# Optimization experiments

Hardware: AMD Instinct MI355X
Metric: run time of the kernel (lower is better)

## Reference

```python
import math
import jax, jax.numpy as jnp
from jax import lax
import numpy as np

D_MODEL = 1024
BATCH = 2
SEQ = 8192
DEPTH = 1

SSD_EXPAND = 2
D_INNER = SSD_EXPAND * D_MODEL
SSD_HEAD_DIM = 64
SSD_HEADS = D_INNER // SSD_HEAD_DIM
SSD_GROUPS = 4
D_STATE = 128
CONV_WIDTH = 4
SSD_CHUNK = 128
D_XBC = D_INNER + 2 * SSD_GROUPS * D_STATE
DIFF_HEADS = 8
DIFF_HEAD_DIM = 64
DIFF_V_DIM = 2 * DIFF_HEAD_DIM
DIFF_QK = DIFF_HEADS * 2 * DIFF_HEAD_DIM
DIFF_V = DIFF_HEADS * DIFF_V_DIM
Q_BLOCK = 128
MEM_LEN = 256
MEM_HEADS = 4
MEM_HEAD_DIM = D_MODEL // MEM_HEADS
PEER_HEADS = 8
PEER_N_KEYS = 128
PEER_N_EXPERTS = PEER_N_KEYS * PEER_N_KEYS
PEER_D_KEY = 256
PEER_HALF = PEER_D_KEY // 2
PEER_TOPK = 16
PEER_BLOCK = 128
ALPHA = (2 * DEPTH) ** 0.25
BETA = (8 * DEPTH) ** -0.25
LN_EPS = 1e-5
RMS_EPS = 1e-5
D_IN_PROJ = D_INNER + D_XBC + SSD_HEADS + 2 * DIFF_QK + DIFF_V + 2 * D_MODEL


def _split_cols(h):
    sizes = (D_INNER, D_XBC, SSD_HEADS, DIFF_QK, DIFF_QK, DIFF_V, D_MODEL, D_MODEL)
    offs = np.cumsum(sizes)[:-1].tolist()
    return jnp.split(h, offs, axis=-1)


def layer_norm(x, g, b):
    xf = x.astype(jnp.float32)
    mu = jnp.mean(xf, axis=-1, keepdims=True)
    var = jnp.mean(jnp.square(xf - mu), axis=-1, keepdims=True)
    return ((xf - mu) * lax.rsqrt(var + LN_EPS) * g + b).astype(x.dtype)


def rms_norm(x, w):
    xf = x.astype(jnp.float32)
    xf = xf * lax.rsqrt(jnp.mean(jnp.square(xf), axis=-1, keepdims=True) + RMS_EPS)
    return (xf * w).astype(x.dtype)


def causal_dwconv(x, w, b):
    y = lax.conv_general_dilated(
        x, w[:, None, :], window_strides=(1,), padding=[(CONV_WIDTH - 1, 0)],
        dimension_numbers=("NWC", "WIO", "NWC"), feature_group_count=x.shape[-1])
    return y + b


def ssd_chunked(X, dtA, Bm, Cm):
    b, l, h, p = X.shape
    g, n = Bm.shape[2], Bm.shape[3]
    e = h // g
    c = l // SSD_CHUNK
    L = SSD_CHUNK
    X = X.reshape(b, c, L, g, e, p)
    A = dtA.astype(jnp.float32).reshape(b, c, L, g, e)
    Bm = Bm.reshape(b, c, L, g, n)
    Cm = Cm.reshape(b, c, L, g, n)
    Acs = jnp.cumsum(A, axis=2)
    AcsT = jnp.moveaxis(Acs, 2, -1)
    seg = AcsT[..., :, None] - AcsT[..., None, :]
    tril = jnp.tril(jnp.ones((L, L), dtype=bool))
    decay = jnp.exp(jnp.where(tril, seg, -jnp.inf))
    CB = jnp.einsum("bclgn,bcsgn->bcgls", Cm, Bm)
    M = CB[:, :, :, None] * decay
    y_diag = jnp.einsum("bcgels,bcsgep->bclgep", M, X)
    decay_states = jnp.exp(Acs[:, :, -1:] - Acs)
    states = jnp.einsum("bclgn,bclgep->bcgepn", Bm, X * decay_states[..., None])
    chunk_decay = jnp.exp(Acs[:, :, -1])

    def step(h_prev, inp):
        st, dec = inp
        return h_prev * dec[..., None, None] + st, h_prev

    h0 = jnp.zeros_like(states[:, 0])
    _, prev = lax.scan(step, h0, (jnp.moveaxis(states, 1, 0), jnp.moveaxis(chunk_decay, 1, 0)))
    prev = jnp.moveaxis(prev, 0, 1)
    y_off = jnp.einsum("bclgn,bcgepn->bclgep", Cm, prev) * jnp.exp(Acs)[..., None]
    return (y_diag + y_off).reshape(b, l, h, p)


def mamba2_branch(z, xbc, dt_raw, conv_w, conv_b, dt_bias, a_log, d_skip, norm_w):
    bsz, seq, _ = z.shape
    xbc = jax.nn.silu(causal_dwconv(xbc, conv_w, conv_b))
    xs, bm, cm = jnp.split(xbc, [D_INNER, D_INNER + SSD_GROUPS * D_STATE], axis=-1)
    dt = jax.nn.softplus(dt_raw.astype(jnp.float32) + dt_bias.astype(jnp.float32))
    a = -jnp.exp(a_log.astype(jnp.float32))
    xh = xs.reshape(bsz, seq, SSD_HEADS, SSD_HEAD_DIM)
    y = ssd_chunked(xh * dt[..., None], dt * a,
                    bm.reshape(bsz, seq, SSD_GROUPS, D_STATE),
                    cm.reshape(bsz, seq, SSD_GROUPS, D_STATE))
    y = y + d_skip[:, None] * xh
    y = y.reshape(bsz, seq, D_INNER) * jax.nn.silu(z)
    yg = y.astype(jnp.float32).reshape(bsz, seq, SSD_GROUPS, D_INNER // SSD_GROUPS)
    yg = yg * lax.rsqrt(jnp.mean(jnp.square(yg), axis=-1, keepdims=True) + RMS_EPS)
    return (yg.reshape(bsz, seq, D_INNER) * norm_w).astype(z.dtype)


def diff_attention(q, k, v, lam, lambda_init, subln_w):
    bsz, seq, _ = q.shape
    nb = seq // Q_BLOCK
    qb = q.reshape(bsz, nb, Q_BLOCK, DIFF_HEADS, 2, DIFF_HEAD_DIM).transpose(1, 0, 3, 4, 2, 5)
    qb = qb * (DIFF_HEAD_DIM ** -0.5)
    kt = k.reshape(bsz, seq, DIFF_HEADS, 2, DIFF_HEAD_DIM).transpose(0, 2, 3, 1, 4)
    vt = v.reshape(bsz, seq, DIFF_HEADS, DIFF_V_DIM).transpose(0, 2, 1, 3)
    key_pos = jnp.arange(seq)

    def one_block(args):
        qblk, blk = args
        s = jnp.einsum("bhmqd,bhmkd->bhmqk", qblk, kt).astype(jnp.float32)
        q_pos = blk * Q_BLOCK + jnp.arange(Q_BLOCK)
        s = jnp.where(key_pos[None, :] <= q_pos[:, None], s, -jnp.inf)
        p = jax.nn.softmax(s, axis=-1)
        att = p[:, :, 0] - lam * p[:, :, 1]
        return jnp.einsum("bhqk,bhkv->bhqv", att.astype(vt.dtype), vt)

    o = lax.map(one_block, (qb, jnp.arange(nb)))
    o = o.transpose(1, 0, 3, 2, 4).reshape(bsz, seq, DIFF_HEADS, DIFF_V_DIM)
    o = rms_norm(o, subln_w) * (1.0 - lambda_init)
    return o.reshape(bsz, seq, DIFF_V)


def memory_cross_attention(x, mem, wq, wk, wv, wo):
    bsz, seq, _ = x.shape
    m = mem.shape[1]
    q = (x @ wq).reshape(bsz, seq, MEM_HEADS, MEM_HEAD_DIM)
    k = (mem @ wk).reshape(bsz, m, MEM_HEADS, MEM_HEAD_DIM)
    v = (mem @ wv).reshape(bsz, m, MEM_HEADS, MEM_HEAD_DIM)
    s = jnp.einsum("bshd,bmhd->bhsm", q, k).astype(jnp.float32) * (MEM_HEAD_DIM ** -0.5)
    p = jax.nn.softmax(s, axis=-1).astype(x.dtype)
    o = jnp.einsum("bhsm,bmhd->bshd", p, v).reshape(bsz, seq, D_MODEL)
    return o @ wo


def peer_ffn(x, wq, sub_keys, peer_u, peer_v):
    bsz, seq, _ = x.shape
    q = (x @ wq).reshape(bsz, seq, PEER_HEADS, 2, PEER_HALF)
    s = jnp.einsum("bshtd,htkd->bshtk", q, sub_keys).astype(jnp.float32)
    top_s, top_i = lax.top_k(s, PEER_TOPK)
    cand_s = (top_s[..., 0, :, None] + top_s[..., 1, None, :]).reshape(bsz, seq, PEER_HEADS, PEER_TOPK * PEER_TOPK)
    cand_i = (top_i[..., 0, :, None] * PEER_N_KEYS + top_i[..., 1, None, :]).reshape(bsz, seq, PEER_HEADS, PEER_TOPK * PEER_TOPK)
    best_s, best_j = lax.top_k(cand_s, PEER_TOPK)
    idx = jnp.take_along_axis(cand_i, best_j, axis=-1)
    gate = jax.nn.softmax(best_s, axis=-1).astype(x.dtype)
    nb = seq // PEER_BLOCK

    def blockify(t):
        return t.reshape(bsz, nb, PEER_BLOCK, *t.shape[2:]).swapaxes(0, 1)

    def one_block(args):
        xb, ib, gb = args
        u = jnp.take(peer_u, ib, axis=0)
        hid = jnp.einsum("bqhkd,bqd->bqhk", u, xb)
        w = gb * jax.nn.gelu(hid, approximate=False)
        vv = jnp.take(peer_v, ib, axis=0)
        return jnp.einsum("bqhk,bqhkd->bqd", w, vv)

    y = lax.map(one_block, (blockify(x), blockify(idx), blockify(gate)))
    return y.swapaxes(0, 1).reshape(bsz, seq, D_MODEL)


def setup_inputs(seed: int = 0) -> dict:
    key = jax.random.key(seed)
    ks = iter(jax.random.split(key, 40))

    def nrm(shape, std):
        return jax.random.normal(next(ks), shape, jnp.float32) * std

    def near_one(shape):
        return 1.0 + 0.01 * jax.random.normal(next(ks), shape, jnp.float32)

    dt0 = jnp.exp(jax.random.uniform(next(ks), (DEPTH, SSD_HEADS), jnp.float32,
                                     math.log(1e-3), math.log(1e-1)))
    dt_bias = dt0 + jnp.log(-jnp.expm1(-dt0))
    a_log = jnp.log(jax.random.uniform(next(ks), (DEPTH, SSD_HEADS), jnp.float32, 1.0, 16.0))
    return {
        "x": nrm((BATCH, SEQ, D_MODEL), 1.0),
        "mem": nrm((BATCH, MEM_LEN, D_MODEL), 1.0),
        "w_in": nrm((DEPTH, D_MODEL, D_IN_PROJ), D_MODEL ** -0.5),
        "conv_w": nrm((DEPTH, CONV_WIDTH, D_XBC), CONV_WIDTH ** -0.5),
        "conv_b": nrm((DEPTH, D_XBC), 0.01),
        "dt_bias": dt_bias,
        "a_log": a_log,
        "d_skip": near_one((DEPTH, SSD_HEADS)),
        "ssd_norm_w": near_one((DEPTH, D_INNER)),
        "w_ssd_br": nrm((DEPTH, D_INNER, D_MODEL), D_INNER ** -0.5),
        "lam_q": nrm((DEPTH, 2, DIFF_HEAD_DIM), 0.1),
        "lam_k": nrm((DEPTH, 2, DIFF_HEAD_DIM), 0.1),
        "subln_w": near_one((DEPTH, DIFF_V_DIM)),
        "w_diff_br": nrm((DEPTH, DIFF_V, D_MODEL), DIFF_V ** -0.5),
        "gate_bias": nrm((DEPTH, 2, D_MODEL), 0.01),
        "w_o": nrm((DEPTH, D_MODEL, D_MODEL), BETA * D_MODEL ** -0.5),
        "ln1_g": near_one((DEPTH, D_MODEL)),
        "ln1_b": nrm((DEPTH, D_MODEL), 0.01),
        "w_cq": nrm((DEPTH, D_MODEL, D_MODEL), D_MODEL ** -0.5),
        "w_ck": nrm((DEPTH, D_MODEL, D_MODEL), D_MODEL ** -0.5),
        "w_cv": nrm((DEPTH, D_MODEL, D_MODEL), D_MODEL ** -0.5),
        "w_co": nrm((DEPTH, D_MODEL, D_MODEL), BETA * D_MODEL ** -0.5),
        "ln2_g": near_one((DEPTH, D_MODEL)),
        "ln2_b": nrm((DEPTH, D_MODEL), 0.01),
        "w_pq": nrm((DEPTH, D_MODEL, PEER_HEADS * PEER_D_KEY), D_MODEL ** -0.5),
        "sub_keys": nrm((DEPTH, PEER_HEADS, 2, PEER_N_KEYS, PEER_HALF), PEER_HALF ** -0.5),
        "peer_u": nrm((DEPTH, PEER_N_EXPERTS, D_MODEL), D_MODEL ** -0.5),
        "peer_v": nrm((DEPTH, PEER_N_EXPERTS, D_MODEL), BETA * PEER_HEADS ** -0.5),
        "ln3_g": near_one((DEPTH, D_MODEL)),
# ... rest of the reference not shown
```

## Files before the change

kernel.hip:

```cpp
#include <hip/hip_runtime.h>
#include <hip/hip_cooperative_groups.h>
namespace cg = cooperative_groups;
#include <cstdio>
#include <cstdint>
#include <cmath>
#include <type_traits>

typedef unsigned short bf16_t;
typedef float f32x4 __attribute__((ext_vector_type(4)));
typedef unsigned u32x4 __attribute__((ext_vector_type(4)));
typedef unsigned u32x2 __attribute__((ext_vector_type(2)));

constexpr int D = 1024, BATCH = 2, SEQ = 8192, M = BATCH * SEQ;
constexpr int DI = 2048, NH = 32, HP = 64, NG = 4, DS = 128, DXBC = 3072;
constexpr int AH = 8, AD = 64, AV = 128;
constexpr int MEML = 256, MH = 4, MHD = 256;
constexpr int PH = 8, PK = 128, PDK = 256, PHALF = 128, PTOP = 16;
constexpr int NIN = 10272, NINP = 10240;
constexpr float ALPHA = 1.189207115002721f;
constexpr float LOG2E = 1.4426950408889634f;
constexpr float QSCALE = 0.125f * LOG2E;
constexpr float CQSCALE = 0.0625f * LOG2E;
constexpr float LAMBDA_INIT = 0.2f;
constexpr int HC_Z = 0, HC_XBC = 2048, HC_Q = 5120, HC_K = 6144, HC_V = 7168, HC_GS = 8192, HC_GA = 9216, HP_ = NINP;
// ... 142 lines not shown
#pragma unroll
                for (int n = 0; n < 2; ++n) acc[a][b][m][n] = (f32x4){0.f, 0.f, 0.f, 0.f};
    bf16x8 At[4][2], B0[2][2], B1[2][2];
    const char* cA = (const char*)g.A + (size_t)cur.pm * tstepA; const char* cB = (const char*)g.Bt + (size_t)cur.pn * tstepB;
    PG8_STAGE(PG8_SB(0, 0), cB, voffB); PG8_STAGE(PG8_SB(0, 1), cB + hstepB, voffB); PG8_STAGE(PG8_SA(0, 0), cA, voffA); PG8_STAGE(PG8_SA(0, 1), cA + hstepA, voffA);
    if (wr == 1) PG8_BAR;
    PG8_WAIT_V(2); PG8_BAR;
    PG8_STAGE(PG8_SB(1, 0), cB + kstep, voffB); PG8_STAGE(PG8_SA(1, 0), cA + kstep, voffA); PG8_STAGE(PG8_SB(1, 1), cB + hstepB + kstep, voffB);
    PG8_WAIT_V(6); PG8_BAR;
    for (;;) {
        const bool has_next = S.next(ui + 1, nxt);
        const char* nA = has_next ? (const char*)g.A + (size_t)nxt.pm * tstepA : cA; const char* nB = has_next ? (const char*)g.Bt + (size_t)nxt.pn * tstepB : cB;
        for (int t = 0; t < nt; t += 2) {
            const bool last = (t == nt - 2);
            const char* a1 = cA + (size_t)(t + 1) * kstep;
            const char* a2 = last ? nA : cA + (size_t)(t + 2) * kstep; const char* b2 = last ? nB : cB + (size_t)(t + 2) * kstep;
            const char* a3 = a2 + kstep; const char* b3 = b2 + kstep;
            PG8_LDB(B0, 0, 0); PG8_LDB(B1, 0, 1); PG8_SCHED; PG8_LDA(At, 0, 0); PG8_STAGE(PG8_SA(1, 1), a1 + hstepA, voffA);
            PG8_WAIT_V(8); PG8_WAIT_L(0); PG8_BAR; PG8_MMA(0, 0, At, B0); PG8_MMA(0, 1, At, B1); PG8_BAR; PG8_SCHED;
            PG8_LDA(At, 0, 1); PG8_STAGE(PG8_SB(0, 0), b2, voffB); PG8_STAGE(PG8_SB(0, 1), b2 + hstepB, voffB); PG8_STAGE(PG8_SA(0, 0), a2, voffA);
            PG8_WAIT_V(8); PG8_WAIT_L(0); PG8_BAR; PG8_MMA(1, 0, At, B0); PG8_MMA(1, 1, At, B1); PG8_BAR; PG8_SCHED;
            PG8_LDB(B0, 1, 0); PG8_LDB(B1, 1, 1); PG8_SCHED; PG8_LDA(At, 1, 0); PG8_STAGE(PG8_SA(0, 1), a2 + hstepA, voffA);
            PG8_WAIT_V(8); PG8_WAIT_L(0); PG8_BAR; PG8_MMA(0, 0, At, B0); PG8_MMA(0, 1, At, B1); PG8_BAR; PG8_SCHED;
            PG8_LDA(At, 1, 1); PG8_STAGE(PG8_SB(1, 0), b3, voffB); PG8_STAGE(PG8_SB(1, 1), b3 + hstepB, voffB); PG8_STAGE(PG8_SA(1, 0), a3, voffA);
            PG8_WAIT_V(8); PG8_WAIT_L(0); PG8_BAR; PG8_MMA(1, 0, At, B0); PG8_MMA(1, 1, At, B1); PG8_BAR; PG8_SCHED;
        }
        if constexpr (ALIGN_EPI) { if (wr == 0) PG8_BAR; }
        E(acc, cur, wr, wc, fr, fq);
        if (!has_next) break;
#pragma unroll
        for (int a = 0; a < 2; ++a)
#pragma unroll
            for (int b = 0; b < 2; ++b)
#pragma unroll
                for (int m = 0; m < 4; ++m)
#pragma unroll
                    for (int n = 0; n < 2; ++n) acc[a][b][m][n] = (f32x4){0.f, 0.f, 0.f, 0.f};
        cur = nxt; cA = nA; cB = nB; ++ui;
        if constexpr (ALIGN_EPI) { if (wr == 1) PG8_BAR; }
    }
    PG8_WAIT_V(0);
    if constexpr (!ALIGN_EPI) { if (wr == 0) PG8_BAR; }
    PG8_BAR;
#undef PG8_SA
#undef PG8_SB
#undef PG8_STAGE
#undef PG8_LDA
#undef PG8_LDB
#undef PG8_MMA
#undef PG8_WAIT_V
#undef PG8_WAIT_L
#undef PG8_BAR
#undef PG8_SCHED
}
}
constexpr int LDS_BYTES = 148480;
namespace dattn {
#define DA_LAS __attribute__((address_space(3)))
typedef short bf16x8 __attribute__((ext_vector_type(8)));
typedef short s16x4 __attribute__((ext_vector_type(4)));
typedef float f32x16 __attribute__((ext_vector_type(16)));
constexpr int KP = 272, VP = 320, KBUF = 64 * KP, VBUF = 64 * VP, BUF = KBUF + VBUF, XOFF = 2 * BUF, LDS_NEED = XOFF + 65536;
static_assert(LDS_NEED <= 147456, "attention LDS");
__device__ __forceinline__ unsigned cvtpk(float lo, float hi) { typedef float f2 __attribute__((ext_vector_type(2))); typedef __bf16 b2 __attribute__((ext_vector_type(2))); f2 v = {lo, hi}; b2 b = __builtin_convertvector(v, b2); return __builtin_bit_cast(unsigned, b); }
__device__ __forceinline__ s16x4 vtr(const DA_LAS unsigned char* p) { typedef short v4i16_t __attribute__((ext_vector_type(4))); return __builtin_bit_cast(s16x4, __builtin_amdgcn_ds_read_tr16_b64_v4i16((DA_LAS v4i16_t*)p)); }
template <bool STORE = true> __device__ __forceinline__ void unit(DA_LAS unsigned char* lds, bf16_t* Hb, int h, int qb, const float* __restrict__ subln_w, float lam) {
    const int tid = opaque_tid(), lane = tid & 63, w = __builtin_amdgcn_readfirstlane(tid >> 6), mp = w >> 2, rb = w & 3, c32 = lane & 31, hh = lane >> 5;
    const int qrow = 128 * qb + 32 * rb + c32;
    bf16x8 qf[4];
    { const bf16_t* qp = Hb + (size_t)qrow * HP_ + HC_Q + h * 128 + 64 * mp + 8 * hh;
#pragma unroll
      for (int s = 0; s < 4; ++s) qf[s] = *(const bf16x8*)(qp + 16 * s); }
    const int srow = tid >> 4, sch = tid & 15;
    const bf16_t* kg = Hb + HC_K + h * 128 + sch * 8; const bf16_t* vg = Hb + HC_V + h * 128 + sch * 8;
    const int nt = 2 * qb + 2;
    u32x4 kr[2], vr[2];
#define DA_LOAD(t) do { _Pragma("unroll") for (int j = 0; j < 2; ++j) { const size_t ro = (size_t)(64 * (t) + srow + 32 * j) * HP_; kr[j] = *(const u32x4*)(kg + ro); vr[j] = *(const u32x4*)(vg + ro); } } while (0)
#define DA_WRITE(buf) do { _Pragma("unroll") for (int j = 0; j < 2; ++j) { *(DA_LAS u32x4*)(lds + (buf) * BUF + (srow + 32 * j) * KP + sch * 16) = kr[j]; *(DA_LAS u32x4*)(lds + (buf) * BUF + KBUF + (srow + 32 * j) * VP + sch * 16) = vr[j]; } } while (0)
    DA_LOAD(0); DA_WRITE(0);
    __syncthreads();
    f32x16 oT[4];
#pragma unroll
    for (int i = 0; i < 4; ++i) oT[i] = (f32x16){0.f, 0.f, 0.f, 0.f, 0.f, 0.f, 0.f, 0.f, 0.f, 0.f, 0.f, 0.f, 0.f, 0.f, 0.f, 0.f};
    float mrow = -INFINITY, lrow = 0.f;
    const int koff = c32 * KP + (64 * mp + 8 * hh) * 2;
    const int voff = KBUF + (4 * hh + ((lane & 15) >> 2)) * VP + (16 * ((lane >> 4) & 1) + 4 * (lane & 3)) * 2;
    for (int t = 0; t < nt; ++t) {
        const int cur = t & 1;
        if (t + 1 < nt) DA_LOAD(t + 1);
        if (!(t == nt - 1 && rb <= 1)) {
            const DA_LAS unsigned char* kb = lds + cur * BUF + koff;
            f32x16 s0 = (f32x16){0.f, 0.f, 0.f, 0.f, 0.f, 0.f, 0.f, 0.f, 0.f, 0.f, 0.f, 0.f, 0.f, 0.f, 0.f, 0.f}, s1 = s0;
            bf16x8 kf0[4], kf1[4];
#pragma unroll
            for (int s = 0; s < 4; ++s) { kf0[s] = *(const DA_LAS bf16x8*)(kb + s * 32); kf1[s] = *(const DA_LAS bf16x8*)(kb + 32 * KP + s * 32); }
            __builtin_amdgcn_s_setprio(1);
#pragma unroll
            for (int s = 0; s < 4; ++s) {
                s0 = __builtin_amdgcn_mfma_f32_32x32x16_bf16(kf0[s], qf[s], s0, 0, 0, 0);
                s1 = __builtin_amdgcn_mfma_f32_32x32x16_bf16(kf1[s], qf[s], s1, 0, 0, 0);
            }
            __builtin_amdgcn_s_setprio(0);
            if (t >= nt - 2) {
                const int k0 = 64 * t + 4 * hh;
#pragma unroll
                for (int r = 0; r < 16; ++r) { const int key = k0 + (r & 3) + 8 * (r >> 2); if (key > qrow) s0[r] = -INFINITY; if (key + 32 > qrow) s1[r] = -INFINITY; }
            }
            float mx = fmaxf(s0[0], s1[0]);
#pragma unroll
            for (int r = 1; r < 16; ++r) mx = fmaxf(mx, fmaxf(s0[r], s1[r]));
            mx = fmaxf(mx, __shfl_xor(mx, 32));
            if (__any(mx > mrow + 8.f)) {
                const float mnew = fmaxf(mrow, mx), alpha = __builtin_amdgcn_exp2f(mrow - mnew);
                mrow = mnew; lrow *= alpha;
#pragma unroll
                for (int i = 0; i < 4; ++i)
#pragma unroll
                    for (int r = 0; r < 16; ++r) oT[i][r] *= alpha;
            }
            float ps = 0.f;
#pragma unroll
            for (int r = 0; r < 16; ++r) { s0[r] = __builtin_amdgcn_exp2f(s0[r] - mrow); s1[r] = __builtin_amdgcn_exp2f(s1[r] - mrow); ps += s0[r] + s1[r]; }
            lrow += ps;
            bf16x8 pf[2][2];
#pragma unroll
            for (int s = 0; s < 2; ++s) {
                u32x4 a, b;
                a.x = cvtpk(s0[8 * s], s0[8 * s + 1]); a.y = cvtpk(s0[8 * s + 2], s0[8 * s + 3]); a.z = cvtpk(s0[8 * s + 4], s0[8 * s + 5]); a.w = cvtpk(s0[8 * s + 6], s0[8 * s + 7]);
                b.x = cvtpk(s1[8 * s], s1[8 * s + 1]); b.y = cvtpk(s1[8 * s + 2], s1[8 * s + 3]); b.z = cvtpk(s1[8 * s + 4], s1[8 * s + 5]); b.w = cvtpk(s1[8 * s + 6], s1[8 * s + 7]);
                pf[0][s] = __builtin_bit_cast(bf16x8, a); pf[1][s] = __builtin_bit_cast(bf16x8, b);
            }
            const DA_LAS unsigned char* vb = lds + cur * BUF + voff;
#define DA_LDV(dst, db) do { _Pragma("unroll") for (int i_ = 0; i_ < 4; ++i_) { const s16x4 lo_ = vtr(vb + (16 * i_) * VP + (db) * 64), hi_ = vtr(vb + (16 * i_ + 8) * VP + (db) * 64); \
                dst[i_] = (bf16x8){lo_[0], lo_[1], lo_[2], lo_[3], hi_[0], hi_[1], hi_[2], hi_[3]}; } } while (0)
#define DA_MM(src, db) do { _Pragma("unroll") for (int i_ = 0; i_ < 4; ++i_) oT[db] = __builtin_amdgcn_mfma_f32_32x32x16_bf16(src[i_], pf[i_ >> 1][i_ & 1], oT[db], 0, 0, 0); } while (0)
            bf16x8 va[4], vq[4];
            DA_LDV(va, 0);
            DA_LDV(vq, 1); __builtin_amdgcn_s_setprio(1); DA_MM(va, 0); __builtin_amdgcn_s_setprio(0);
            DA_LDV(va, 2); __builtin_amdgcn_s_setprio(1); DA_MM(vq, 1); __builtin_amdgcn_s_setprio(0);
            DA_LDV(vq, 3); __builtin_amdgcn_s_setprio(1); DA_MM(va, 2); __builtin_amdgcn_s_setprio(0);
            __builtin_amdgcn_s_setprio(1); DA_MM(vq, 3);
#undef DA_LDV
#undef DA_MM
            __builtin_amdgcn_s_setprio(0);
        }
        if (t + 1 < nt) DA_WRITE(cur ^ 1);
        __syncthreads();
    }
#undef DA_LOAD
#undef DA_WRITE
    const float inv = 1.f / (lrow + __shfl_xor(lrow, 32));
    DA_LAS float* X = (DA_LAS float*)(lds + XOFF) + rb * 4096 + lane;
    if (mp == 1) {
#pragma unroll
        for (int i = 0; i < 4; ++i)
#pragma unroll
            for (int r = 0; r < 16; ++r) X[(i * 16 + r) * 64] = oT[i][r] * inv;
    }
    __syncthreads();
    if (mp == 0) {
        float ss = 0.f;
#pragma unroll
        for (int i = 0; i < 4; ++i)
#pragma unroll
            for (int r = 0; r < 16; ++r) { const float o = oT[i][r] * inv - lam * X[(i * 16 + r) * 64]; oT[i][r] = o; ss += o * o; }
        ss += __shfl_xor(ss, 32);
        const float rr = rsqrtf(ss * (1.f / 128.f) + 1e-5f) * (1.f - LAMBDA_INIT);
        bf16_t* op = Hb + (size_t)qrow * HP_ + HC_Q + h * 128 + 4 * hh;
#pragma unroll
        for (int i = 0; i < 4; ++i)
#pragma unroll
            for (int g = 0; g < 4; ++g) { const int d0 = 32 * i + 8 * g; const f32x4 sw = *(const f32x4*)(subln_w + d0 + 4 * hh);
                uint2 o; o.x = pk2(oT[i][4 * g] * rr * sw.x, oT[i][4 * g + 1] * rr * sw.y); o.y = pk2(oT[i][4 * g + 2] * rr * sw.z, oT[i][4 * g + 3] * rr * sw.w);
                if (STORE || o.x == 0x12345u) *(uint2*)(op + d0) = o; }
    }
    __syncthreads();
}
}
namespace ssd {
#define SS_LAS __attribute__((address_space(3)))
typedef short bf16x8 __attribute__((ext_vector_type(8)));
typedef short s16x4 __attribute__((ext_vector_type(4)));
typedef float f32x16 __attribute__((ext_vector_type(16)));
constexpr int XP = 192;
constexpr int BPT = 320;
constexpr int CP = 272;
__device__ __forceinline__ s16x4 vtr(const SS_LAS unsigned char* p) { typedef short v4i16_t __attribute__((ext_vector_type(4))); return __builtin_bit_cast(s16x4, __builtin_amdgcn_ds_read_tr16_b64_v4i16((SS_LAS v4i16_t*)p)); }
__device__ __forceinline__ unsigned cvtpk(float lo, float hi) { typedef float f2 __attribute__((ext_vector_type(2))); typedef __bf16 b2 __attribute__((ext_vector_type(2))); f2 v = {lo, hi}; b2 b = __builtin_convertvector(v, b2); return __builtin_bit_cast(unsigned, b); }
__device__ __forceinline__ void acs_tables(SS_LAS float* ACS, SS_LAS float* DTS, const float* __restrict__ DTb, const float* __restrict__ a_log, int c, int g) {
    const int tid_ = opaque_tid(); const int lane = tid_ & 63, e = __builtin_amdgcn_readfirstlane(tid_ >> 6), h = 8 * g + e;
    const float a = -expf(a_log[h]);
    const float d0 = DTb[(size_t)(128 * c + 2 * lane) * 32 + h], d1 = DTb[(size_t)(128 * c + 2 * lane + 1) * 32 + h];
    const float a0 = d0 * a, a1 = d1 * a;
    float sc = a0 + a1;
#pragma unroll
    for (int o = 1; o < 64; o <<= 1) { const float v = __shfl_up(sc, o); if (lane >= o) sc += v; }
    const float ex = sc - (a0 + a1);
    ACS[(2 * lane) * 8 + e] = ex + a0; ACS[(2 * lane + 1) * 8 + e] = ex + a0 + a1;
    DTS[(2 * lane) * 8 + e] = d0; DTS[(2 * lane + 1) * 8 + e] = d1;
}
template <int NT, class F> __device__ __forceinline__ void conv_item(const bf16_t* __restrict__ Hb, int t0, int l0, int xch0, const float* __restrict__ conv_w, const float* __restrict__ conv_b, F sink) {
    float w[4][8], bias[8];
#pragma unroll
    for (int j = 0; j < 4; ++j) { const f32x4 a = *(const f32x4*)(conv_w + j * DXBC + xch0), b = *(const f32x4*)(conv_w + j * DXBC + xch0 + 4); w[j][0] = a.x; w[j][1] = a.y; w[j][2] = a.z; w[j][3] = a.w; w[j][4] = b.x; w[j][5] = b.y; w[j][6] = b.z; w[j][7] = b.w; }
    { const f32x4 a = *(const f32x4*)(conv_b + xch0), b = *(const f32x4*)(conv_b + xch0 + 4); bias[0] = a.x; bias[1] = a.y; bias[2] = a.z; bias[3] = a.w; bias[4] = b.x; bias[5] = b.y; bias[6] = b.z; bias[7] = b.w; }
// ... 110 lines not shown
        _Pragma("unroll") for (int ks_ = 0; ks_ < 8; ++ks_) pdst[ks_] = *(const bf16x8*)(pp_ + 16 * ks_); \
        const bf16_t* zp_ = Hb + (size_t)(128 * c + lrow) * HP_ + HC_Z + g * 512 + (e_) * 64 + 32 * pb + 4 * hh; \
        _Pragma("unroll") for (int q_ = 0; q_ < 4; ++q_) zdst[q_] = *(const u32x2*)(zp_ + 8 * q_); } while (0)
    SS_PREF(pcur, zcur, 0);
    for (int e = 0; e < 8; ++e) {
        const int h = 8 * g + e;
        if (e + 1 < 8 && tid >= 256) stageX(e + 1, tid - 256, (e + 1) & 1);
        bf16x8 pnext[8]; u32x2 znext[4];
        { const int en = (e + 1 < 8) ? e + 1 : 7; SS_PREF(pnext, znext, en); }
        const int xoff = (e & 1) ? C_X1 : C_X0;
        f32x16 acc = (f32x16){0.f, 0.f, 0.f, 0.f, 0.f, 0.f, 0.f, 0.f, 0.f, 0.f, 0.f, 0.f, 0.f, 0.f, 0.f, 0.f};
        {
            const SS_LAS unsigned char* cp = lds + C_CS + lrow * CP + 16 * hh;
#pragma unroll
            for (int ks = 0; ks < 8; ++ks) acc = __builtin_amdgcn_mfma_f32_32x32x16_bf16(pcur[ks], *(const SS_LAS bf16x8*)(cp + 32 * ks), acc, 0, 0, 0);
        }
        const float al = ACS[lrow * 8 + e], eal = __expf(al);
#pragma unroll
        for (int r = 0; r < 16; ++r) acc[r] *= eal;
        for (int sb = 0; sb <= lb; ++sb) {
            const SS_LAS unsigned* cbp = (const SS_LAS unsigned*)(lds + C_CBT) + (sb * 4 + lb) * 512 + lane;
            float m[16];
#pragma unroll
            for (int q = 0; q < 8; ++q) { const unsigned u = cbp[q * 64]; m[2 * q] = bflo(u); m[2 * q + 1] = bfhi(u); }
#pragma unroll
            for (int r = 0; r < 16; ++r) { const int srow = 32 * sb + (r & 3) + 8 * (r >> 2) + 4 * hh;
                const float f = __expf(al - ACS[srow * 8 + e]) * DTS[srow * 8 + e];
                m[r] = (srow <= lrow) ? m[r] * f : 0.f; }
            const SS_LAS unsigned char* xp = lds + xoff + (32 * sb + 4 * hh + rsel) * XP + (32 * pb + csel) * 2;
#pragma unroll
            for (int ks = 0; ks < 2; ++ks) {
                const s16x4 x0 = vtr(xp + (16 * ks) * XP), x1 = vtr(xp + (16 * ks + 8) * XP);
                const bf16x8 xf = (bf16x8){x0[0], x0[1], x0[2], x0[3], x1[0], x1[1], x1[2], x1[3]};
                u32x4 mm; mm.x = cvtpk(m[8 * ks], m[8 * ks + 1]); mm.y = cvtpk(m[8 * ks + 2], m[8 * ks + 3]); mm.z = cvtpk(m[8 * ks + 4], m[8 * ks + 5]); mm.w = cvtpk(m[8 * ks + 6], m[8 * ks + 7]);
                acc = __builtin_amdgcn_mfma_f32_32x32x16_bf16(xf, __builtin_bit_cast(bf16x8, mm), acc, 0, 0, 0);
            }
        }
        const float dsk = d_skip[h];
        const SS_LAS unsigned char* xr = lds + xoff + lrow * XP + (32 * pb + 4 * hh) * 2;
        unsigned yt[8];
#pragma unroll
        for (int q = 0; q < 4; ++q) {
            const u32x2 zz = zcur[q]; const u32x2 xx = *(const SS_LAS u32x2*)(xr + 16 * q);
            const float zv[4] = {bflo(zz.x), bfhi(zz.x), bflo(zz.y), bfhi(zz.y)}, xv[4] = {bflo(xx.x), bfhi(xx.x), bflo(xx.y), bfhi(xx.y)};
            float y[4];
#pragma unroll
            for (int k = 0; k < 4; ++k) { y[k] = (acc[4 * q + k] + dsk * xv[k]) * (zv[k] * __builtin_amdgcn_rcpf(1.f + __expf(-zv[k]))); ssq += y[k] * y[k]; }
            yt[2 * q] = cvtpk(y[0], y[1]); yt[2 * q + 1] = cvtpk(y[2], y[3]);
        }
#define SS_YSET(E) case E: { _Pragma("unroll") for (int q_ = 0; q_ < 8; ++q_) ypk[E][q_] = yt[q_]; } break;
        switch (e) { SS_YSET(0) SS_YSET(1) SS_YSET(2) SS_YSET(3) SS_YSET(4) SS_YSET(5) SS_YSET(6) default: { _Pragma("unroll") for (int q_ = 0; q_ < 8; ++q_) ypk[7][q_] = yt[q_]; } break; }
#undef SS_YSET
#pragma unroll
        for (int ks = 0; ks < 8; ++ks) pcur[ks] = pnext[ks];
#pragma unroll
        for (int q = 0; q < 4; ++q) zcur[q] = znext[q];
        __syncthreads();
    }
#undef SS_PREF
    ssq += __shfl_xor(ssq, 32);
    if (hh == 0) SSQ[pb * 128 + lrow] = ssq;
    __syncthreads();
    const float rstd = rsqrtf((SSQ[lrow] + SSQ[128 + lrow]) * (1.f / 512.f) + 1e-5f);
    bf16_t* op = Hb + (size_t)(128 * c + lrow) * HP_ + HC_Z + g * 512 + 32 * pb + 4 * hh;
    const float* nw = norm_w + g * 512 + 32 * pb + 4 * hh;
#pragma unroll
    for (int e = 0; e < 8; ++e)
#pragma unroll
        for (int q = 0; q < 4; ++q) { const f32x4 n4 = *(const f32x4*)(nw + e * 64 + 8 * q);
            uint2 o; o.x = cvtpk(bflo(ypk[e][2 * q]) * rstd * n4.x, bfhi(ypk[e][2 * q]) * rstd * n4.y); o.y = cvtpk(bflo(ypk[e][2 * q + 1]) * rstd * n4.z, bfhi(ypk[e][2 * q + 1]) * rstd * n4.w);
            if (STORE || o.x == 0x12345u) *(uint2*)(op + e * 64 + 8 * q) = o; }
    __syncthreads();
}
}


namespace psel {
#define PS_LAS __attribute__((address_space(3)))
typedef short bf16x8 __attribute__((ext_vector_type(8)));
typedef float f32x16 __attribute__((ext_vector_type(16)));
__device__ __forceinline__ int ord(float f) { const int b = __builtin_bit_cast(int, f); return b ^ ((b >> 31) & 0x7fffffff); }
__device__ __forceinline__ float unord(int t) { return __builtin_bit_cast(float, t ^ ((t >> 31) & 0x7fffffff)); }
#define PS_INS(top, v) do { int v_ = (v); _Pragma("unroll") for (int i_ = 0; i_ < 16; ++i_) { const int hi_ = max(top[i_], v_); v_ = min(top[i_], v_); top[i_] = hi_; } } while (0)
__device__ __forceinline__ void step(PS_LAS int* EX, const bf16_t* __restrict__ QP, const bf16_t* __restrict__ SUBK, int* __restrict__ IDX, float* __restrict__ GATE, int tok0, int hp) {
    const int tid = opaque_tid(), lane = tid & 63, w1 = __builtin_amdgcn_readfirstlane(tid >> 6), c32 = lane & 31, hh = lane >> 5;
    {
        const int tile = w1 >> 2, hsel = (w1 >> 1) & 1, half = w1 & 1, h = 2 * hp + hsel;
        const bf16_t* qp = QP + (size_t)(tok0 + 32 * tile + c32) * 2048 + h * 256 + half * 128 + 8 * hh;
        const bf16_t* kp = SUBK + ((size_t)(h * 2 + half) * 128 + c32) * 128 + 8 * hh;
        bf16x8 qf[8];
#pragma unroll
        for (int ks = 0; ks < 8; ++ks) qf[ks] = *(const bf16x8*)(qp + 16 * ks);
        int top[16];
#pragma unroll
        for (int i = 0; i < 16; ++i) top[i] = (int)0x80000000;
        bf16x8 kfa[8], kfb[8];
#define PS_LDK(dst, mt_) do { _Pragma("unroll") for (int ks_ = 0; ks_ < 8; ++ks_) dst[ks_] = *(const bf16x8*)(kp + (size_t)(32 * (mt_)) * 128 + 16 * ks_); } while (0)
#define PS_TILE(src, mt_) do { f32x16 acc_ = (f32x16){0.f, 0.f, 0.f, 0.f, 0.f, 0.f, 0.f, 0.f, 0.f, 0.f, 0.f, 0.f, 0.f, 0.f, 0.f, 0.f}; \
            _Pragma("unroll") for (int ks_ = 0; ks_ < 8; ++ks_) acc_ = __builtin_amdgcn_mfma_f32_32x32x16_bf16(src[ks_], qf[ks_], acc_, 0, 0, 0); \
            _Pragma("unroll") for (int r_ = 0; r_ < 16; ++r_) { const int key_ = 32 * (mt_) + (r_ & 3) + 8 * (r_ >> 2) + 4 * hh; const int v__ = (ord(acc_[r_]) & ~127) | (127 - key_); PS_INS(top, v__); } } while (0)
        PS_LDK(kfa, 0);
        PS_LDK(kfb, 1); PS_TILE(kfa, 0);
        PS_LDK(kfa, 2); PS_TILE(kfb, 1);
        PS_LDK(kfb, 3); PS_TILE(kfa, 2);
        PS_TILE(kfb, 3);
#undef PS_LDK
#undef PS_TILE
        int oth[16];
#pragma unroll
        for (int i = 0; i < 16; ++i) oth[i] = __shfl_xor(top[i], 32);
#pragma unroll
        for (int i = 0; i < 16; ++i) PS_INS(top, oth[i]);
        if (hh == 0) {
#pragma unroll
            for (int i = 0; i < 16; ++i) EX[(w1 * 16 + i) * 32 + c32] = top[i];
        }
    }
    __syncthreads();
    if (lane < 16) {
        const int task = w1 * 16 + lane, th = task >> 5, tok32 = task & 31, tile = th >> 1, hsel = th & 1, h = 2 * hp + hsel;
        const PS_LAS int* ea = EX + ((th * 2 + 0) * 16) * 32 + tok32; const PS_LAS int* eb = EX + ((th * 2 + 1) * 16) * 32 + tok32;
        float as[16], bs[16];
#pragma unroll
        for (int i = 0; i < 16; ++i) { as[i] = unord(ea[i * 32] & ~127); bs[i] = unord(eb[i * 32] & ~127); }
        int top[16];
#pragma unroll
        for (int i = 0; i < 16; ++i) top[i] = (int)0x80000000;
#pragma unroll
        for (int i = 0; i < 16; ++i)
#pragma unroll
            for (int j = 0; j < 16; ++j) if ((i + 1) * (j + 1) <= 16) { const int v = (ord(as[i] + bs[j]) & ~255) | (255 - (i * 16 + j)); PS_INS(top, v); }
        float sc[16]; int id[16];
#pragma unroll
        for (int r = 0; r < 16; ++r) { const int cn = 255 - (top[r] & 255), i = cn >> 4, j = cn & 15; const int pa = ea[i * 32], pb = eb[j * 32];
            sc[r] = unord(pa & ~127) + unord(pb & ~127); id[r] = (127 - (pa & 127)) * 128 + (127 - (pb & 127)); }
        float sum = 0.f; const float mx = sc[0];
#pragma unroll
        for (int r = 0; r < 16; ++r) { sc[r] = __expf(sc[r] - mx); sum += sc[r]; }
        const size_t o = (size_t)(tok0 + 32 * tile + tok32) * 128 + h * 16;
        const float inv = 1.f / sum;
#pragma unroll
        for (int r = 0; r < 16; r += 4) { *(f32x4*)(GATE + o + r) = (f32x4){sc[r] * inv, sc[r + 1] * inv, sc[r + 2] * inv, sc[r + 3] * inv}; *(u32x4*)(IDX + o + r) = (u32x4){(unsigned)id[r], (unsigned)id[r + 1], (unsigned)id[r + 2], (unsigned)id[r + 3]}; }
    }
    __syncthreads();
}
}


namespace xattn {
#define XA_LAS __attribute__((address_space(3)))
typedef short bf16x8 __attribute__((ext_vector_type(8)));
typedef short s16x4 __attribute__((ext_vector_type(4)));
typedef float f32x16 __attribute__((ext_vector_type(16)));
constexpr int RP = 528;
__device__ __forceinline__ unsigned cvtpk(float lo, float hi) { typedef float f2 __attribute__((ext_vector_type(2))); typedef __bf16 b2 __attribute__((ext_vector_type(2))); f2 v = {lo, hi}; b2 b = __builtin_convertvector(v, b2); return __builtin_bit_cast(unsigned, b); }
__device__ __forceinline__ void stage(XA_LAS unsigned char* lds, const bf16_t* __restrict__ src, int pitch, int tid) {
#pragma unroll 4
    for (int i = 0; i < 16; ++i) { const int q = tid + 512 * i, row = q >> 5, ch = q & 31; *(XA_LAS u32x4*)(lds + row * RP + ch * 16) = *(const u32x4*)(src + (size_t)row * pitch + ch * 8); }
}
__device__ __forceinline__ void unit(XA_LAS unsigned char* lds, const bf16_t* __restrict__ QC, const bf16_t* __restrict__ KC, const bf16_t* __restrict__ VcT, bf16_t* __restrict__ XO, int tg, int h) {
    const int tid = opaque_tid(), lane = tid & 63, w = __builtin_amdgcn_readfirstlane(tid >> 6), c32 = lane & 31, hh = lane >> 5, b = tg >> 5;
    const int tok = 256 * tg + 32 * w + c32;
    stage(lds, KC + (size_t)b * MEML * D + h * 256, D, tid);
    bf16x8 pf[8][2]; float inv;
    {
        bf16x8 qf[16];
        const bf16_t* qp = QC + (size_t)tok * D + h * 256 + 8 * hh;
#pragma unroll
        for (int ks = 0; ks < 16; ++ks) qf[ks] = *(const bf16x8*)(qp + 16 * ks);
        __syncthreads();
        f32x16 acc[8];
        const XA_LAS unsigned char* kb = lds + c32 * RP + 16 * hh;
#pragma unroll
        for (int mt = 0; mt < 8; ++mt) {
            acc[mt] = (f32x16){0.f, 0.f, 0.f, 0.f, 0.f, 0.f, 0.f, 0.f, 0.f, 0.f, 0.f, 0.f, 0.f, 0.f, 0.f, 0.f};
#pragma unroll
            for (int ks = 0; ks < 16; ++ks) acc[mt] = __builtin_amdgcn_mfma_f32_32x32x16_bf16(*(const XA_LAS bf16x8*)(kb + (32 * mt) * RP + 32 * ks), qf[ks], acc[mt], 0, 0, 0);
        }
        float mx = acc[0][0];
#pragma unroll
        for (int mt = 0; mt < 8; ++mt)
#pragma unroll
            for (int r = 0; r < 16; ++r) mx = fmaxf(mx, acc[mt][r]);
        mx = fmaxf(mx, __shfl_xor(mx, 32));
        float sum = 0.f;
#pragma unroll
        for (int mt = 0; mt < 8; ++mt)
#pragma unroll
            for (int r = 0; r < 16; ++r) { acc[mt][r] = __builtin_amdgcn_exp2f(acc[mt][r] - mx); sum += acc[mt][r]; }
        sum += __shfl_xor(sum, 32); inv = 1.f / sum;
#pragma unroll
        for (int mt = 0; mt < 8; ++mt)
#pragma unroll
            for (int s2 = 0; s2 < 2; ++s2) { u32x4 a; a.x = cvtpk(acc[mt][8 * s2], acc[mt][8 * s2 + 1]); a.y = cvtpk(acc[mt][8 * s2 + 2], acc[mt][8 * s2 + 3]); a.z = cvtpk(acc[mt][8 * s2 + 4], acc[mt][8 * s2 + 5]); a.w = cvtpk(acc[mt][8 * s2 + 6], acc[mt][8 * s2 + 7]);
                pf[mt][s2] = __builtin_bit_cast(bf16x8, a); }
    }
    __syncthreads();
    stage(lds, VcT + ((size_t)b * D + h * 256) * MEML, MEML, tid);
    __syncthreads();
    const XA_LAS unsigned char* vb = lds + c32 * RP + 8 * hh;
    bf16_t* op = XO + (size_t)tok * D + h * 256 + 4 * hh;
#pragma unroll 1
    for (int dt = 0; dt < 8; ++dt) {
        f32x16 acc = (f32x16){0.f, 0.f, 0.f, 0.f, 0.f, 0.f, 0.f, 0.f, 0.f, 0.f, 0.f, 0.f, 0.f, 0.f, 0.f, 0.f};
#pragma unroll
        for (int mt = 0; mt < 8; ++mt)
#pragma unroll
            for (int s2 = 0; s2 < 2; ++s2) {
                const s16x4 lo = *(const XA_LAS s16x4*)(vb + (32 * dt) * RP + (32 * mt + 16 * s2) * 2), hi = *(const XA_LAS s16x4*)(vb + (32 * dt) * RP + (32 * mt + 16 * s2 + 8) * 2);
                const bf16x8 vf = (bf16x8){lo[0], lo[1], lo[2], lo[3], hi[0], hi[1], hi[2], hi[3]};
                acc = __builtin_amdgcn_mfma_f32_32x32x16_bf16(vf, pf[mt][s2], acc, 0, 0, 0);
            }
#pragma unroll
        for (int q = 0; q < 4; ++q) { u32x2 o; o.x = cvtpk(acc[4 * q] * inv, acc[4 * q + 1] * inv); o.y = cvtpk(acc[4 * q + 2] * inv, acc[4 * q + 3] * inv); *(u32x2*)(op + 32 * dt + 8 * q) = o; }
    }
    __syncthreads();
}
}

namespace sp {
#define SP_LAS __attribute__((address_space(3)))
#define SP_LDSWAIT() do { asm volatile("s_waitcnt lgkmcnt(0)" ::: "memory"); } while (0)
__device__ __forceinline__ void transpose_item(const float* __restrict__ W, int ldw, int col0, int K, int nblk, bf16_t* __restrict__ WT, int row_off, SP_LAS float* scr, int item, int lane) {
    const int kb = item / nblk, nb = item % nblk, k0 = 64 * kb, n0 = 32 * nb;
#pragma unroll 8
    for (int i = 0; i < 32; ++i) { const int kk = 2 * i + (lane >> 5); scr[kk * 33 + (lane & 31)] = W[(size_t)(k0 + kk) * ldw + col0 + n0 + (lane & 31)]; }
    SP_LDSWAIT();
// ... 449 lines not shown
        }
        const float* x = PIN(0);
        sp::cvt_range(x, (bf16_t*)(ws + WS_XB), (size_t)M * D / 4, gtid, gthreads);
        sp::cvt_range(PIN(1), (bf16_t*)(ws + WS_MEMB), (size_t)BATCH * MEML * D / 4, gtid, gthreads);
        sp::cvt_range(PIN(25), (bf16_t*)(ws + WS_SUBK), (size_t)PH * 2 * PK * PHALF / 4, gtid, gthreads);
        __syncthreads();
        sp::dt_stage_w((SP_LAS float*)lds, w_in);
        for (int it = c; it < M / 4; it += G) sp::dt_item((SP_LAS float*)lds, (SP_LAS float*)lds + 32768, (SP_LAS float*)lds + 36896  , x, PIN(5), (float*)(ws + WS_DT), it);
        __syncthreads();
        if (c == 0 && tid == 0) { const float* lam_q = PIN(10); const float* lam_k = PIN(11); float s0 = 0.f, s1 = 0.f;
            for (int i = 0; i < 64; ++i) { s0 += lam_q[i] * lam_k[i]; s1 += lam_q[64 + i] * lam_k[64 + i]; }
            ((float*)(ws + WS_CTL))[CW_LAM] = expf(s0) - expf(s1) + LAMBDA_INIT; }
    }
    GSYNC();
    { PH_BEGIN; unsigned char* ws = PWS;
      run_gemm(lds, (const bf16_t*)(ws + WS_MEMB), D, (const bf16_t*)(ws + WS_WCKV), BATCH * MEML, D, D, EpiPlain{(bf16_t*)(ws + WS_KCVC), D, 1.f});
      for (int bb = 0; bb < BATCH; ++bb)
          run_gemm(lds, (const bf16_t*)(ws + WS_WCKV) + (size_t)D * D, D, (const bf16_t*)(ws + WS_MEMB) + (size_t)bb * MEML * D, D, MEML, D, EpiPlain{(bf16_t*)(ws + WS_KCVC) + (size_t)BATCH * MEML * D + (size_t)bb * D * MEML, MEML, 1.f});
      run_gemm(lds, (const bf16_t*)(ws + WS_XB), D, (const bf16_t*)(ws + WS_WIN), SEQ, NINP, D, EpiInProj{(bf16_t*)(ws + WS_H), PIN(14)}); }
    GSYNC();
#pragma unroll 1
    for (int b = 0; b < BATCH; ++b) {
        { PH_BEGIN; unsigned char* ws = PWS; const int c = blockIdx.x, G = gridDim.x;
          bf16_t* H = (bf16_t*)(ws + WS_H); const float* DTb = (const float*)(ws + WS_DT) + (size_t)b * SEQ * 32;
          for (int u = c; u < 256; u += G) ssd::phaseA_unit((SS_LAS unsigned char*)lds, H, DTb, PIN(3), PIN(4), PIN(6), (bf16_t*)(ws + WS_T1), (float*)(ws + WS_CTL) + 1024, u >> 2, u & 3);
          const float lam = ((const float*)(ws + WS_CTL))[CW_LAM]; const float* subln_w = PIN(12);
#if PROBE_ATTN
          for (int u = c; u < 256; u += G) { const int h = u >> 5, j = u & 31;
              dattn::unit<false>((DA_LAS unsigned char*)lds, H, h, 63 - j, subln_w, lam);
              dattn::unit<false>((DA_LAS unsigned char*)lds, H, h, j, subln_w, lam); }
#endif
          for (int u = c; u < 256; u += G) { const int h = u >> 5, j = u & 31;
              dattn::unit((DA_LAS unsigned char*)lds, H, h, 63 - j, subln_w, lam);
              dattn::unit((DA_LAS unsigned char*)lds, H, h, j, subln_w, lam); } }
        GSYNC();
        { PH_BEGIN; unsigned char* ws = PWS; const int tid = opaque_tid();
          for (size_t i = (size_t)blockIdx.x * 512 + tid; i < 131072; i += (size_t)gridDim.x * 512) ssd::scan_phase((bf16_t*)(ws + WS_T1), (const float*)(ws + WS_CTL) + 1024, (int)i); }
        GSYNC();
        { PH_BEGIN; unsigned char* ws = PWS; const int c = blockIdx.x, G = gridDim.x;
#if PROBE_SSD
          for (int u = c; u < 256; u += G) ssd::phaseA_unit((SS_LAS unsigned char*)lds, (bf16_t*)(ws + WS_H), (const float*)(ws + WS_DT) + (size_t)b * SEQ * 32, PIN(3), PIN(4), PIN(6), (bf16_t*)(POUT + (size_t)SEQ * D), (float*)(ws + WS_CTL) + 8192, u >> 2, u & 3);
          for (int u = c; u < 256; u += G) ssd::phaseC_unit<false>((SS_LAS unsigned char*)lds, (bf16_t*)(ws + WS_H), (const float*)(ws + WS_DT) + (size_t)b * SEQ * 32, PIN(3), PIN(4), PIN(6), PIN(7), PIN(8), (const bf16_t*)(ws + WS_T1), u >> 2, u & 3);
#endif
          for (int u = c; u < 256; u += G) ssd::phaseC_unit((SS_LAS unsigned char*)lds, (bf16_t*)(ws + WS_H), (const float*)(ws + WS_DT) + (size_t)b * SEQ * 32, PIN(3), PIN(4), PIN(6), PIN(7), PIN(8), (const bf16_t*)(ws + WS_T1), u >> 2, u & 3); }
        GSYNC();
        { PH_BEGIN; unsigned char* ws = PWS; bf16_t* H = (bf16_t*)(ws + WS_H); float* T1 = (float*)(ws + WS_T1);
          run_gemm(lds, H + HC_Z, HP_, (const bf16_t*)(ws + WS_WSSD), SEQ, D, DI, EpiGate1{H, T1});
          run_gemm(lds, H + HC_Q, HP_, (const bf16_t*)(ws + WS_WDIFF), SEQ, D, D, EpiGate2{H, T1});
          if (b == BATCH - 1 && 2 * (int)blockIdx.x >= (int)gridDim.x) { const int tid = opaque_tid(); const int half = (gridDim.x + 1) / 2;
              const size_t gt = (size_t)(blockIdx.x - half) * 512 + tid, gn = (size_t)(gridDim.x - half) * 512;
              sp::cvt_fp8_range(PIN(26), ws + WS_PU, (size_t)PK * PK * D / 16, sp::PEER_SU, gt, gn);
              sp::cvt_fp8_range(PIN(27), ws + WS_PV, (size_t)PK * PK * D / 16, sp::PEER_SV, gt, gn); } }
        GSYNC();
        { PH_BEGIN; unsigned char* ws = PWS;
          run_gemm(lds, (const bf16_t*)(ws + WS_H) + HC_K, HP_, (const bf16_t*)(ws + WS_WO), SEQ, D, D, EpiResid{PIN(0), POUT, b * SEQ, 0}); }
        GSYNC();
        if (b + 1 < BATCH) {
            { PH_BEGIN; unsigned char* ws = PWS;
              run_gemm(lds, (const bf16_t*)(ws + WS_XB) + (size_t)(b + 1) * SEQ * D, D, (const bf16_t*)(ws + WS_WIN), SEQ, NINP, D, EpiInProj{(bf16_t*)(ws + WS_H), PIN(14)}); }
            GSYNC();
        }
    }
    { PH_BEGIN; unsigned char* ws = PWS; const int tid = opaque_tid(), lane = tid & 63, wave = __builtin_amdgcn_readfirstlane(tid >> 6), c = blockIdx.x, G = gridDim.x;
      float* out = POUT; const float* g = PIN(16); const float* bb = PIN(17); bf16_t* XB = (bf16_t*)(ws + WS_X1B);
      for (int r = c * 8 + wave; r < M; r += G * 8) sp::ln_row(out, g, bb, XB, r, lane); }
    GSYNC();
    { PH_BEGIN; unsigned char* ws = PWS;
      run_gemm(lds, (const bf16_t*)(ws + WS_X1B), D, (const bf16_t*)(ws + WS_WCQ), M, D, D, EpiPlain{(bf16_t*)(ws + WS_QC), D, CQSCALE}); }
    GSYNC();
    { PH_BEGIN; unsigned char* ws = PWS; const int c = blockIdx.x, G = gridDim.x;
      for (int u = c; u < 256; u += G) xattn::unit((XA_LAS unsigned char*)lds, (const bf16_t*)(ws + WS_QC), (const bf16_t*)(ws + WS_KCVC), (const bf16_t*)(ws + WS_KCVC) + (size_t)BATCH * MEML * D, (bf16_t*)(ws + WS_XO), u >> 2, u & 3); }
    GSYNC();
    { PH_BEGIN; unsigned char* ws = PWS; float* out = POUT;
      run_gemm(lds, (const bf16_t*)(ws + WS_XO), D, (const bf16_t*)(ws + WS_WCO), M, D, D, EpiResid{out, out, 0, 0}); }
    GSYNC();
    { PH_BEGIN; unsigned char* ws = PWS; const int tid = opaque_tid(), lane = tid & 63, wave = __builtin_amdgcn_readfirstlane(tid >> 6), c = blockIdx.x, G = gridDim.x;
      float* out = POUT; const float* g = PIN(22); const float* bb = PIN(23); bf16_t* XB = (bf16_t*)(ws + WS_X1B);
      for (int r = c * 8 + wave; r < M; r += G * 8) sp::ln_row(out, g, bb, XB, r, lane); }
    GSYNC();
    { PH_BEGIN; unsigned char* ws = PWS;
      run_gemm(lds, (const bf16_t*)(ws + WS_X1B), D, (const bf16_t*)(ws + WS_WPQ), M, 2048, D, EpiPlain{(bf16_t*)(ws + WS_QP), 2048, 1.f}); }
    GSYNC();
    { PH_BEGIN; unsigned char* ws = PWS; const int c = blockIdx.x, G = gridDim.x;
      for (int t = 64 * c; t < M; t += 64 * G)
          for (int hp = 0; hp < 4; ++hp) psel::step((PS_LAS int*)lds, (const bf16_t*)(ws + WS_QP), (const bf16_t*)(ws + WS_SUBK), (int*)(ws + WS_IDX), (float*)(ws + WS_GATE), t, hp); }
    GSYNC();
    { PH_BEGIN; unsigned char* ws = PWS; const int tid = opaque_tid(), lane = tid & 63, wave = __builtin_amdgcn_readfirstlane(tid >> 6);
      const peer2::Own o = peer2::ownership((unsigned*)(ws + WS_CTL), (P2_LAS unsigned*)lds, 0, wave);
      for (int jj = o.j; jj < 8; jj += o.nsl) peer2::u_wave(POUT, ws + WS_PU, (const int*)(ws + WS_IDX), (float*)(ws + WS_PART), jj, o.rank, o.nrank, lane); }
    GSYNC();
    { PH_BEGIN; unsigned char* ws = PWS; const int tid = opaque_tid(), lane = tid & 63, wave = __builtin_amdgcn_readfirstlane(tid >> 6);
      const peer2::Own o = peer2::ownership((unsigned*)(ws + WS_CTL), (P2_LAS unsigned*)lds, 1, wave);
      for (int jj = o.j; jj < 8; jj += o.nsl) peer2::v_wave(POUT, ws + WS_PV, (const int*)(ws + WS_IDX), (const float*)(ws + WS_GATE), (const float*)(ws + WS_PART), (P2_LAS float*)lds + 64 + wave * 128, jj, o.rank, o.nrank, lane); }
    GSYNC();
    { PH_BEGIN; const int tid = opaque_tid(), lane = tid & 63, wave = __builtin_amdgcn_readfirstlane(tid >> 6);
      float* out = POUT; const float* g3 = PIN(28); const float* b3 = PIN(29);
      for (int r = blockIdx.x * 8 + wave; r < M; r += gridDim.x * 8) peer2::ln_row_plain(out, g3, b3, r, lane); }
}

extern "C" void kernel_launch(void* const* d_in, const int* in_sizes, int n_in, void* d_out, int out_size, void* d_ws, size_t ws_size, hipStream_t stream) {
    static int grid_blocks = 0;
    if (grid_blocks == 0) {
        if (n_in != 30 || out_size != M * D || ws_size < WS_END) { fprintf(stderr, "kernel_launch: unexpected sizes n_in %d out %d ws %zu (need %zu)\n", n_in, out_size, ws_size, (size_t)WS_END); grid_blocks = -1; return; }
        int dev = 0, cus = 0, per_cu = 0;
        (void)hipGetDevice(&dev); (void)hipDeviceGetAttribute(&cus, hipDeviceAttributeMultiprocessorCount, dev);
        (void)hipFuncSetAttribute((const void*)hybrid_fwd, hipFuncAttributeMaxDynamicSharedMemorySize, LDS_BYTES);
        if (hipOccupancyMaxActiveBlocksPerMultiprocessor(&per_cu, (const void*)hybrid_fwd, 512, LDS_BYTES) != hipSuccess || per_cu < 1) { fprintf(stderr, "kernel_launch: occupancy query failed (%d)\n", per_cu); per_cu = 1; }
        (void)hipGetLastError();
        grid_blocks = cus * 1;
    }
    if (grid_blocks < 0) return;
    if (hipMemsetAsync(d_ws, 0, 65536, stream) != hipSuccess) { fprintf(stderr, "kernel_launch: memset of control words failed\n"); return; }
    Params p{};
    for (int i = 0; i < 30; ++i) p.in[i] = (const float*)d_in[i];
    p.out = (float*)d_out; p.ws = (unsigned char*)d_ws;
    void* args[] = {&p};
    hipError_t e = hipLaunchCooperativeKernel((const void*)hybrid_fwd, dim3(grid_blocks), dim3(512), args, LDS_BYTES, stream);
    if (e != hipSuccess) fprintf(stderr, "cooperative launch failed: %s (grid %d)\n", hipGetErrorString(e), grid_blocks);
}
```

Baseline: 2.454 ms.

## Fold running max into MFMA accumulator init and batch PEER selection merge stage

```diff
diff --git a/kernel.hip b/kernel.hip
--- a/kernel.hip
+++ b/kernel.hip
@@ -248,7 +248,8 @@
     f32x16 oT[4];
 #pragma unroll
     for (int i = 0; i < 4; ++i) oT[i] = (f32x16){0.f, 0.f, 0.f, 0.f, 0.f, 0.f, 0.f, 0.f, 0.f, 0.f, 0.f, 0.f, 0.f, 0.f, 0.f, 0.f};
-    float mrow = -INFINITY, lrow = 0.f;
+    float lrow = 0.f;
+    f32x16 negm = (f32x16){0.f, 0.f, 0.f, 0.f, 0.f, 0.f, 0.f, 0.f, 0.f, 0.f, 0.f, 0.f, 0.f, 0.f, 0.f, 0.f};
     const int koff = c32 * KP + (64 * mp + 8 * hh) * 2;
     const int voff = KBUF + (4 * hh + ((lane & 15) >> 2)) * VP + (16 * ((lane >> 4) & 1) + 4 * (lane & 3)) * 2;
     for (int t = 0; t < nt; ++t) {
@@ -256,7 +257,7 @@
         if (t + 1 < nt) DA_LOAD(t + 1);
         if (!(t == nt - 1 && rb <= 1)) {
             const DA_LAS unsigned char* kb = lds + cur * BUF + koff;
-            f32x16 s0 = (f32x16){0.f, 0.f, 0.f, 0.f, 0.f, 0.f, 0.f, 0.f, 0.f, 0.f, 0.f, 0.f, 0.f, 0.f, 0.f, 0.f}, s1 = s0;
+            f32x16 s0 = negm, s1 = negm;
             bf16x8 kf0[4], kf1[4];
 #pragma unroll
             for (int s = 0; s < 4; ++s) { kf0[s] = *(const DA_LAS bf16x8*)(kb + s * 32); kf1[s] = *(const DA_LAS bf16x8*)(kb + 32 * KP + s * 32); }
@@ -272,13 +273,17 @@
 #pragma unroll
                 for (int r = 0; r < 16; ++r) { const int key = k0 + (r & 3) + 8 * (r >> 2); if (key > qrow) s0[r] = -INFINITY; if (key + 32 > qrow) s1[r] = -INFINITY; }
             }
-            float mx = fmaxf(s0[0], s1[0]);
-#pragma unroll
-            for (int r = 1; r < 16; ++r) mx = fmaxf(mx, fmaxf(s0[r], s1[r]));
+            float mxa = fmaxf(fmaxf(s0[0], s0[1]), s1[0]), mxb = fmaxf(fmaxf(s0[2], s0[3]), s1[1]);
+            mxa = fmaxf(fmaxf(mxa, s1[2]), s1[3]);
+#pragma unroll
+            for (int r = 4; r < 16; r += 4) { mxa = fmaxf(fmaxf(mxa, s0[r]), s0[r + 1]); mxb = fmaxf(fmaxf(mxb, s0[r + 2]), s0[r + 3]); mxa = fmaxf(fmaxf(mxa, s1[r]), s1[r + 1]); mxb = fmaxf(fmaxf(mxb, s1[r + 2]), s1[r + 3]); }
+            float mx = fmaxf(mxa, mxb);
             mx = fmaxf(mx, __shfl_xor(mx, 32));
-            if (__any(mx > mrow + 8.f)) {
-                const float mnew = fmaxf(mrow, mx), alpha = __builtin_amdgcn_exp2f(mrow - mnew);
-                mrow = mnew; lrow *= alpha;
+            if (__any(mx > 8.f)) {
+                const float dl = fmaxf(mx, 0.f), alpha = __builtin_amdgcn_exp2f(-dl);
+#pragma unroll
+                for (int r = 0; r < 16; ++r) { s0[r] -= dl; s1[r] -= dl; negm[r] -= dl; }
+                lrow *= alpha;
 #pragma unroll
                 for (int i = 0; i < 4; ++i)
 #pragma unroll
@@ -286,7 +291,7 @@
             }
             float ps = 0.f;
 #pragma unroll
-            for (int r = 0; r < 16; ++r) { s0[r] = __builtin_amdgcn_exp2f(s0[r] - mrow); s1[r] = __builtin_amdgcn_exp2f(s1[r] - mrow); ps += s0[r] + s1[r]; }
+            for (int r = 0; r < 16; ++r) { s0[r] = __builtin_amdgcn_exp2f(s0[r]); s1[r] = __builtin_amdgcn_exp2f(s1[r]); ps += s0[r] + s1[r]; }
             lrow += ps;
             bf16x8 pf[2][2];
 #pragma unroll
@@ -563,8 +568,9 @@
 __device__ __forceinline__ int ord(float f) { const int b = __builtin_bit_cast(int, f); return b ^ ((b >> 31) & 0x7fffffff); }
 __device__ __forceinline__ float unord(int t) { return __builtin_bit_cast(float, t ^ ((t >> 31) & 0x7fffffff)); }
 #define PS_INS(top, v) do { int v_ = (v); _Pragma("unroll") for (int i_ = 0; i_ < 16; ++i_) { const int hi_ = max(top[i_], v_); v_ = min(top[i_], v_); top[i_] = hi_; } } while (0)
-__device__ __forceinline__ void step(PS_LAS int* EX, const bf16_t* __restrict__ QP, const bf16_t* __restrict__ SUBK, int* __restrict__ IDX, float* __restrict__ GATE, int tok0, int hp) {
+__device__ __forceinline__ void stage1(PS_LAS int* EXall, const bf16_t* __restrict__ QP, const bf16_t* __restrict__ SUBK, int tok0, int hp) {
     const int tid = opaque_tid(), lane = tid & 63, w1 = __builtin_amdgcn_readfirstlane(tid >> 6), c32 = lane & 31, hh = lane >> 5;
+    PS_LAS int* EX = EXall + hp * 4096;
     {
         const int tile = w1 >> 2, hsel = (w1 >> 1) & 1, half = w1 & 1, h = 2 * hp + hsel;
         const bf16_t* qp = QP + (size_t)(tok0 + 32 * tile + c32) * 2048 + h * 256 + half * 128 + 8 * hh;
@@ -597,9 +603,12 @@
             for (int i = 0; i < 16; ++i) EX[(w1 * 16 + i) * 32 + c32] = top[i];
         }
     }
-    __syncthreads();
-    if (lane < 16) {
-        const int task = w1 * 16 + lane, th = task >> 5, tok32 = task & 31, tile = th >> 1, hsel = th & 1, h = 2 * hp + hsel;
+}
+__device__ __forceinline__ void stage2(PS_LAS int* EXall, int* __restrict__ IDX, float* __restrict__ GATE, int tok0) {
+    const int tid = opaque_tid();
+    {
+        const int hp = tid >> 7, task = tid & 127, th = task >> 5, tok32 = task & 31, tile = th >> 1, hsel = th & 1, h = 2 * hp + hsel;
+        PS_LAS int* EX = EXall + hp * 4096;
         const PS_LAS int* ea = EX + ((th * 2 + 0) * 16) * 32 + tok32; const PS_LAS int* eb = EX + ((th * 2 + 1) * 16) * 32 + tok32;
         float as[16], bs[16];
 #pragma unroll
@@ -623,7 +632,6 @@
 #pragma unroll
         for (int r = 0; r < 16; r += 4) { *(f32x4*)(GATE + o + r) = (f32x4){sc[r] * inv, sc[r + 1] * inv, sc[r + 2] * inv, sc[r + 3] * inv}; *(u32x4*)(IDX + o + r) = (u32x4){(unsigned)id[r], (unsigned)id[r + 1], (unsigned)id[r + 2], (unsigned)id[r + 3]}; }
     }
-    __syncthreads();
 }
 }
 
@@ -1239,8 +1247,11 @@
       run_gemm(lds, (const bf16_t*)(ws + WS_X1B), D, (const bf16_t*)(ws + WS_WPQ), M, 2048, D, EpiPlain{(bf16_t*)(ws + WS_QP), 2048, 1.f}); }
     GSYNC();
     { PH_BEGIN; unsigned char* ws = PWS; const int c = blockIdx.x, G = gridDim.x;
-      for (int t = 64 * c; t < M; t += 64 * G)
-          for (int hp = 0; hp < 4; ++hp) psel::step((PS_LAS int*)lds, (const bf16_t*)(ws + WS_QP), (const bf16_t*)(ws + WS_SUBK), (int*)(ws + WS_IDX), (float*)(ws + WS_GATE), t, hp); }
+      for (int t = 64 * c; t < M; t += 64 * G) {
+          for (int hp = 0; hp < 4; ++hp) psel::stage1((PS_LAS int*)lds, (const bf16_t*)(ws + WS_QP), (const bf16_t*)(ws + WS_SUBK), t, hp);
+          __syncthreads();
+          psel::stage2((PS_LAS int*)lds, (int*)(ws + WS_IDX), (float*)(ws + WS_GATE), t);
+          __syncthreads(); } }
     GSYNC();
     { PH_BEGIN; unsigned char* ws = PWS; const int tid = opaque_tid(), lane = tid & 63, wave = __builtin_amdgcn_readfirstlane(tid >> 6);
       const peer2::Own o = peer2::ownership((unsigned*)(ws + WS_CTL), (P2_LAS unsigned*)lds, 0, wave);
```

New measurement: 2.413 ms. About the same (-1.7%).
